# Kernel tuning notes

Hardware: AMD Instinct MI355X
Metric: run time of the kernel (lower is better)

The kernel has to match this reference:

```python
"""Two post-norm (DeepNorm) hybrid layers of a flow-matching backbone over latent tokens.

Inputs:
  x      (BATCH, SEQ, D_MODEL)      noisy latent tokens, flattened grid t -> (t // GRID_W, t % GRID_W)
  c      (BATCH, D_MODEL)           per-sample conditioning vector (timestep + pooled condition)
  ctx    (BATCH, CTX_LEN, D_MODEL)  context tokens, an un-noised prefix passing through the same layers
  c_ctx  (D_MODEL,)                 learned constant conditioning vector used for the context tokens
  per-layer parameters stacked on a leading DEPTH axis.
Output:
  (BATCH, SEQ, D_MODEL) latent stream after DEPTH layers.

Each layer: adaLN modulation -> one combined input projection whose columns are split among three
parallel head groups (multi-head latent attention, differential attention, chunked spatial-gating MLP)
-> concatenation -> one output projection -> gated DeepNorm post-LayerNorm residual -> gated MLP with a
centred depthwise convolution -> gated DeepNorm post-LayerNorm residual.
Latent queries attend in one softmax over all context keys plus all latent keys; context queries attend to
context keys only. Context tokens carry no position; latent tokens use 2-D axial rotary positions.
"""
import math
import jax
import jax.numpy as jnp
from jax import lax

D_MODEL = 1024
BATCH = 2
SEQ = 8192
DEPTH = 2

CTX_LEN = 256
GRID_W = 64
D_MIX = D_MODEL
MLA_HEADS = 4
MLA_W = D_MIX // 2
MLA_DV = MLA_W // MLA_HEADS
MLA_NOPE = 128
MLA_ROPE = 64
Q_LORA = 384
KV_LORA = 256
DIFF_HEADS = 4
DIFF_W = D_MIX // 4
DIFF_DV = DIFF_W // DIFF_HEADS
DIFF_DQK = DIFF_DV // 2
CHUNK_W = D_MIX - MLA_W - DIFF_W
CHUNK_GROUPS = 4
CHUNK_GW = CHUNK_W // CHUNK_GROUPS
CHUNK = 128
D_FF = 2816
CONV_W = 3
Q_BLOCK = 128
ROPE_BASE = 10000.0
EPS = 1e-6
DN_ALPHA = (2 * DEPTH) ** 0.25
DN_BETA = (8 * DEPTH) ** -0.25
MLA_SCALE = (MLA_NOPE + MLA_ROPE) ** -0.5
DIFF_SCALE = DIFF_DQK ** -0.5
IN_SPLITS = [Q_LORA,
             Q_LORA + KV_LORA,
             Q_LORA + KV_LORA + MLA_ROPE,
             Q_LORA + KV_LORA + MLA_ROPE + DIFF_W,
             Q_LORA + KV_LORA + MLA_ROPE + 2 * DIFF_W,
             Q_LORA + KV_LORA + MLA_ROPE + 3 * DIFF_W]
IN_W = Q_LORA + KV_LORA + MLA_ROPE + 3 * DIFF_W + 2 * CHUNK_W


PARAM_NAMES = ["ada_w", "ada_b", "w_in", "mla_gq", "mla_wuq", "mla_gkv", "mla_wukv",
               "diff_lq1", "diff_lk1", "diff_lq2", "diff_lk2", "diff_subln_g",
               "sgu_ln_g", "sgu_ln_b", "sgu_ws", "sgu_bs", "w_o", "ln1_g", "ln1_b",
               "ffn_wup", "ffn_convw", "ffn_convb", "ffn_wdown", "ln2_g", "ln2_b"]


def layer_norm(x, g, b):
    xf = x.astype(jnp.float32)
    mu = jnp.mean(xf, -1, keepdims=True)
    var = jnp.mean(jnp.square(xf - mu), -1, keepdims=True)
    return ((xf - mu) * lax.rsqrt(var + EPS)).astype(x.dtype) * g + b


def rms_norm(x, g):
    xf = x.astype(jnp.float32)
    return (xf * lax.rsqrt(jnp.mean(xf * xf, -1, keepdims=True) + EPS)).astype(x.dtype) * g


def rope_1d(x, pos):
    n = x.shape[-1] // 2
    inv = ROPE_BASE ** (-jnp.arange(n, dtype=jnp.float32) / n)
    ang = pos.astype(jnp.float32)[:, None] * inv[None, :]
    cos = jnp.cos(ang)[None, :, None, :].astype(x.dtype)
    sin = jnp.sin(ang)[None, :, None, :].astype(x.dtype)
    x1, x2 = x[..., :n], x[..., n:]
    return jnp.concatenate([x1 * cos - x2 * sin, x2 * cos + x1 * sin], -1)


def axial_rope(x, rows, cols):
    half = x.shape[-1] // 2
    return jnp.concatenate([rope_1d(x[..., :half], rows), rope_1d(x[..., half:], cols)], -1)


def attention(q, k, v, scale):
    B, Sq, H, Dk = q.shape
    Dv = v.shape[-1]
    nblk = Sq // Q_BLOCK
    qb = jnp.moveaxis(q.reshape(B, nblk, Q_BLOCK, H, Dk), 1, 0)

    def one_block(qblk):
        s = jnp.einsum('bqhd,bkhd->bhqk', qblk, k).astype(jnp.float32) * scale
        p = jax.nn.softmax(s, axis=-1).astype(v.dtype)
        return jnp.einsum('bhqk,bkhd->bqhd', p, v)

    o = lax.map(one_block, qb)
    return jnp.moveaxis(o, 0, 1).reshape(B, Sq, H, Dv)


def project_stream(z, p, rows, cols):
    B, S, _ = z.shape
    if rows is None:
        rot = lambda t: t
    else:
        rot = lambda t: axial_rope(t, rows, cols)
    q_lat, kv_lat, k_r, dq, dk, dv, zch = jnp.split(z, IN_SPLITS, axis=-1)
    qm = (rms_norm(q_lat, p["mla_gq"]) @ p["mla_wuq"]).reshape(B, S, MLA_HEADS, MLA_NOPE + MLA_ROPE)
    qm = jnp.concatenate([qm[..., :MLA_NOPE], rot(qm[..., MLA_NOPE:])], -1)
    kvm = (rms_norm(kv_lat, p["mla_gkv"]) @ p["mla_wukv"]).reshape(B, S, MLA_HEADS, MLA_NOPE + MLA_DV)
    kr = rot(k_r[:, :, None, :])
    km = jnp.concatenate([kvm[..., :MLA_NOPE], jnp.broadcast_to(kr, (B, S, MLA_HEADS, MLA_ROPE))], -1)
    vm = kvm[..., MLA_NOPE:]

    def two_maps(t):
        t = t.reshape(B, S, DIFF_HEADS, 2, DIFF_DQK)
        return rot(jnp.swapaxes(t, 2, 3).reshape(B, S, 2 * DIFF_HEADS, DIFF_DQK))

    qd = two_maps(dq)
    kd = two_maps(dk)
    vd = jnp.tile(dv.reshape(B, S, DIFF_HEADS, DIFF_DV), (1, 1, 2, 1))
    return qm, km, vm, qd, kd, vd, zch


def chunk_mix(z, p):
    z = jax.nn.gelu(z)
    u, v = jnp.split(z, 2, axis=-1)
    v = layer_norm(v, p["sgu_ln_g"], p["sgu_ln_b"])
    B, S, _ = v.shape
    vg = v.reshape(B, S // CHUNK, CHUNK, CHUNK_GROUPS, CHUNK_GW)
    mixed = jnp.einsum('gpq,bnqgc->bnpgc', p["sgu_ws"], vg) + p["sgu_bs"].T[None, None, :, :, None]
    return u * mixed.reshape(B, S, CHUNK_W)


def mixer(h, hc, rows, cols, p, layer_idx, need_ctx):
    qm, km, vm, qd, kd, vd, zch = project_stream(h @ p["w_in"], p, rows, cols)
    qmc, kmc, vmc, qdc, kdc, vdc, zchc = project_stream(hc @ p["w_in"], p, None, None)
    lam_init = 0.8 - 0.6 * math.exp(-0.3 * layer_idx)
    lam = (jnp.exp(jnp.sum(p["diff_lq1"] * p["diff_lk1"]))
           - jnp.exp(jnp.sum(p["diff_lq2"] * p["diff_lk2"])) + lam_init)

    def merge(o_m, o_d, z_c):
        Bn, Sn = o_m.shape[:2]
        d = o_d[:, :, :DIFF_HEADS] - lam * o_d[:, :, DIFF_HEADS:]
        d = rms_norm(d, p["diff_subln_g"]) * (1.0 - lam_init)
        y = jnp.concatenate([o_m.reshape(Bn, Sn, MLA_W), d.reshape(Bn, Sn, DIFF_W), chunk_mix(z_c, p)], -1)
        return y @ p["w_o"]

    o_m = attention(qm, jnp.concatenate([kmc, km], 1), jnp.concatenate([vmc, vm], 1), MLA_SCALE)
    o_d = attention(qd, jnp.concatenate([kdc, kd], 1), jnp.concatenate([vdc, vd], 1), DIFF_SCALE)
    y = merge(o_m, o_d, zch)
    yc = None
    if need_ctx:
        yc = merge(attention(qmc, kmc, vmc, MLA_SCALE), attention(qdc, kdc, vdc, DIFF_SCALE), zchc)
    return y, yc


def dwconv3(h, w, b):
    hp = jnp.pad(h, ((0, 0), (1, 1), (0, 0)))
    return hp[:, :-2] * w[0] + hp[:, 1:-1] * w[1] + hp[:, 2:] * w[2] + b


def conv_ffn(h, p):
    u = dwconv3(h @ p["ffn_wup"], p["ffn_convw"], p["ffn_convb"])
    gate, val = jnp.split(u, 2, axis=-1)
    return (jax.nn.silu(gate) * val) @ p["ffn_wdown"]


def layer(x, xc, mod, modc, rows, cols, p, layer_idx, need_ctx):
    sh1, sc1, g1, sh2, sc2, g2 = jnp.split(mod, 6, axis=-1)
    csh1, csc1, cg1, csh2, csc2, cg2 = jnp.split(modc, 6, axis=-1)
    y, yc = mixer(x * (1.0 + sc1) + sh1, xc * (1.0 + csc1) + csh1, rows, cols, p, layer_idx, need_ctx)
    x = layer_norm(DN_ALPHA * x + g1 * y, p["ln1_g"], p["ln1_b"])
    x = layer_norm(DN_ALPHA * x + g2 * conv_ffn(x * (1.0 + sc2) + sh2, p), p["ln2_g"], p["ln2_b"])
    if need_ctx:
        xc = layer_norm(DN_ALPHA * xc + cg1 * yc, p["ln1_g"], p["ln1_b"])
        xc = layer_norm(DN_ALPHA * xc + cg2 * conv_ffn(xc * (1.0 + csc2) + csh2, p), p["ln2_g"], p["ln2_b"])
    return x, xc


def setup_inputs(seed: int = 0) -> dict:
    key = jax.random.key(seed)
    ks = iter(jax.random.split(key, 40))
    f32 = jnp.float32
    nrm = lambda shape, s: jax.random.normal(next(ks), shape, f32) * s
    gain = lambda shape: 1.0 + nrm(shape, 0.02)
    L = DEPTH
    return {
        "x": nrm((BATCH, SEQ, D_MODEL), 1.0),
        "c": nrm((BATCH, D_MODEL), 1.0),
        "ctx": nrm((BATCH, CTX_LEN, D_MODEL), 1.0),
        "c_ctx": nrm((D_MODEL,), 1.0),
        "ada_w": nrm((L, D_MODEL, 6 * D_MODEL), 0.5 * D_MODEL ** -0.5),
        "ada_b": nrm((L, 6 * D_MODEL), 0.02),
        "w_in": nrm((L, D_MODEL, IN_W), D_MODEL ** -0.5),
        "mla_gq": gain((L, Q_LORA)),
        "mla_wuq": nrm((L, Q_LORA, MLA_HEADS * (MLA_NOPE + MLA_ROPE)), Q_LORA ** -0.5),
        "mla_gkv": gain((L, KV_LORA)),
        "mla_wukv": nrm((L, KV_LORA, MLA_HEADS * (MLA_NOPE + MLA_DV)), KV_LORA ** -0.5),
        "diff_lq1": nrm((L, DIFF_DQK), 0.1),
        "diff_lk1": nrm((L, DIFF_DQK), 0.1),
        "diff_lq2": nrm((L, DIFF_DQK), 0.1),
        "diff_lk2": nrm((L, DIFF_DQK), 0.1),
        "diff_subln_g": gain((L, DIFF_DV)),
        "sgu_ln_g": gain((L, CHUNK_W)),
        "sgu_ln_b": nrm((L, CHUNK_W), 0.02),
        "sgu_ws": nrm((L, CHUNK_GROUPS, CHUNK, CHUNK), CHUNK ** -0.5),
        "sgu_bs": gain((L, CHUNK_GROUPS, CHUNK)),
        "w_o": nrm((L, D_MIX, D_MODEL), DN_BETA * D_MIX ** -0.5),
        "ln1_g": gain((L, D_MODEL)),
        "ln1_b": nrm((L, D_MODEL), 0.02),
        "ffn_wup": nrm((L, D_MODEL, 2 * D_FF), D_MODEL ** -0.5),
        "ffn_convw": nrm((L, CONV_W, 2 * D_FF), CONV_W ** -0.5),
        "ffn_convb": nrm((L, 2 * D_FF), 0.01),
        "ffn_wdown": nrm((L, D_FF, D_MODEL), DN_BETA * D_FF ** -0.5),
        "ln2_g": gain((L, D_MODEL)),
        "ln2_b": nrm((L, D_MODEL), 0.02),
    }


def reference(x, c, ctx, c_ctx, ada_w, ada_b, w_in, mla_gq, mla_wuq, mla_gkv, mla_wukv,
              diff_lq1, diff_lk1, diff_lq2, diff_lk2, diff_subln_g, sgu_ln_g, sgu_ln_b, sgu_ws, sgu_bs,
              w_o, ln1_g, ln1_b, ffn_wup, ffn_convw, ffn_convb, ffn_wdown, ln2_g, ln2_b):
    S = x.shape[1]
    ROWS = S // GRID_W
    rows = jnp.repeat(jnp.arange(ROWS, dtype=jnp.int32), GRID_W)
    cols = jnp.tile(jnp.arange(GRID_W, dtype=jnp.int32), ROWS)
    stacked = [ada_w, ada_b, w_in, mla_gq, mla_wuq, mla_gkv, mla_wukv,
               diff_lq1, diff_lk1, diff_lq2, diff_lk2, diff_subln_g,
               sgu_ln_g, sgu_ln_b, sgu_ws, sgu_bs, w_o, ln1_g, ln1_b,
               ffn_wup, ffn_convw, ffn_convb, ffn_wdown, ln2_g, ln2_b]
    s_c = jax.nn.silu(c)
    s_cc = jax.nn.silu(c_ctx)
    xc = ctx
    for l in range(DEPTH):
        p = {name: arr[l] for name, arr in zip(PARAM_NAMES, stacked)}
        mod = (s_c @ p["ada_w"] + p["ada_b"])[:, None, :]
        modc = (s_cc @ p["ada_w"] + p["ada_b"])[None, None, :]
        x, xc = layer(x, xc, mod, modc, rows, cols, p, l, l < DEPTH - 1)
    return x
```

## Files before the change

### kernel.hip

```cpp
#include <hip/hip_runtime.h>
#include <hip/hip_cooperative_groups.h>
#include <stdint.h>
#include <cstdio>
namespace cg = cooperative_groups;

typedef unsigned short bf16_t;
typedef short bf16x8 __attribute__((ext_vector_type(8)));
typedef float f32x16 __attribute__((ext_vector_type(16)));
typedef float f32x4 __attribute__((ext_vector_type(4)));
typedef float f32x2 __attribute__((ext_vector_type(2)));
typedef unsigned u32x4 __attribute__((ext_vector_type(4)));
typedef unsigned u32x2 __attribute__((ext_vector_type(2)));

constexpr int DM = 1024, NBATCH = 2, SEQ = 8192, CTX = 256, SB = SEQ + CTX  , T = NBATCH * SB  ;
constexpr int INW = 1984, DFF = 2816, NLAYER = 2;
constexpr int KP = 1088;
constexpr float EPS = 1e-6f;
constexpr float DN_ALPHA = 1.4142135623730951f;
constexpr float LOG2E = 1.4426950408889634f;
constexpr float QS_MLA = 0.07216878364870322f * LOG2E;
constexpr float QS_DIFF = 0.17677669529663687f * LOG2E;

constexpr size_t al256(size_t x) { return (x + 255) / 256 * 256; }
constexpr size_t W_IN = 0;
// ... 502 lines not shown
        float s = 0.f, ss = 0.f;
        for (int i = 0; i < 16; ++i) { const u32x4 w = *(const u32x4*)(rp + i * 8);
#pragma unroll
          for (int e = 0; e < 4; ++e) { const float a = bflo(w[e]), c = bfhi(w[e]); s += a + c; ss += a * a + c * c; } }
        s += __shfl_xor(s, 1); ss += __shfl_xor(ss, 1);
        const float mu = s * (1.f / 256.f); const float var = fmaxf(ss * (1.f / 256.f) - mu * mu, 0.f);
        if (hf == 0) { st[2 * r] = mu; st[2 * r + 1] = rsqrtf(var + EPS); }
      }
      __syncthreads();
      const bf16_t* Ws = wl + W_SG;
      for (int g = g0; g < g0 + 1; ++g) {
        {
          const int r = tid >> 2, q4 = tid & 3; const bf16_t* rp = zc + (size_t)(t0 + r) * 512 + 256 + g * 64 + q4 * 16;
          const float mu = st[2 * r], rs = st[2 * r + 1];
          const float* lg = pp->sgu_ln_g + l * 256 + g * 64 + q4 * 16; const float* lb = pp->sgu_ln_b + l * 256 + g * 64 + q4 * 16;
#pragma unroll
          for (int i = 0; i < 2; ++i) { const u32x4 w = *(const u32x4*)(rp + i * 8);
#pragma unroll
            for (int e = 0; e < 4; ++e) { const int c = i * 8 + 2 * e;
              vT[(q4 * 16 + c) * 136 + r] = f2bf((bflo(w[e]) - mu) * rs * lg[c] + lb[c]);
              vT[(q4 * 16 + c + 1) * 136 + r] = f2bf((bfhi(w[e]) - mu) * rs * lg[c + 1] + lb[c + 1]); } }
        }
        __syncthreads();
        if (wid < 4) {
          f32x16 a0 = {}, a1 = {};
          const bf16_t* wrow = Ws + ((size_t)g * 128 + 32 * wid + c31) * 128 + hi * 8;
#pragma unroll
          for (int ks = 0; ks < 8; ++ks) {
            const bf16x8 a = *(const bf16x8*)(wrow + ks * 16);
            const bf16x8 b0 = *(const bf16x8*)((const char*)vT + (c31) * 272 + ks * 32 + hi * 16);
            const bf16x8 b1 = *(const bf16x8*)((const char*)vT + (32 + c31) * 272 + ks * 32 + hi * 16);
            a0 = __builtin_amdgcn_mfma_f32_32x32x16_bf16(a, b0, a0, 0, 0, 0);
            a1 = __builtin_amdgcn_mfma_f32_32x32x16_bf16(a, b1, a1, 0, 0, 0);
          }
#pragma unroll
          for (int r = 0; r < 16; ++r) { const int pr = 32 * wid + crow(r, hi); const float bs = pp->sgu_bs[(l * 4 + g) * 128 + pr];
            const size_t t = (size_t)(t0 + pr);
            const float u0 = bf2f(zc[t * 512 + g * 64 + c31]), u1 = bf2f(zc[t * 512 + g * 64 + 32 + c31]);
            Y[t * KP + 768 + g * 64 + c31] = f2bf(u0 * (a0[r] + bs)); Y[t * KP + 768 + g * 64 + 32 + c31] = f2bf(u1 * (a1[r] + bs)); }
        }
        __syncthreads();
      }
    }
  }
}

__device__ __forceinline__ bf16x8 pack8(const f32x16& pv, int base) {
  u32x4 w; w[0] = cvtpk(pv[base], pv[base + 1]); w[1] = cvtpk(pv[base + 2], pv[base + 3]); w[2] = cvtpk(pv[base + 4], pv[base + 5]); w[3] = cvtpk(pv[base + 6], pv[base + 7]);
  return *(bf16x8*)&w;
}
__device__ __forceinline__ bf16x8 ld_vfrag(const char* base) { return *(const bf16x8*)base; }
__device__ __forceinline__ int kperm(int r) { return (r & ~12) | ((r & 4) << 1) | ((r & 8) >> 1); }

constexpr int MLA_KS = 400, MLA_KBYTES = 64 * MLA_KS, VT_S = 144, MLA_VBYTES = 128 * VT_S, MLA_STAGE = MLA_KBYTES + MLA_VBYTES;
constexpr int DF_KS = 144, DF_KBYTES = 64 * DF_KS, DF_VBYTES = 64 * VT_S, DF_STAGE = DF_KBYTES + DF_VBYTES;

template <int NKS>
__device__ __forceinline__ f32x16 qk_tile(const char* krow, const bf16x8* qf, const f32x16& negm) {
  f32x16 p = __builtin_amdgcn_mfma_f32_32x32x16_bf16(*(const bf16x8*)krow, qf[0], negm, 0, 0, 0);
#pragma unroll
  for (int ks = 1; ks < NKS; ++ks) p = __builtin_amdgcn_mfma_f32_32x32x16_bf16(*(const bf16x8*)(krow + ks * 32), qf[ks], p, 0, 0, 0);
  return p;
}
template <int NOB>
__device__ __forceinline__ void sm_pv(f32x16& p, const char* vrow, f32x16& negm, float& m, f32x16& lacc, f32x16* oT, bool first, f32x16* pend) {
  float pm = p[0];
#pragma unroll
  for (int r = 1; r < 16; ++r) pm = fmaxf(pm, p[r]);
  if (first || !__all(pm <= 8.f)) {
    const float pmx = fmaxf(pm, __shfl_xor(pm, 32));
    const float d = first ? pmx : fmaxf(pmx, 0.f);
    if (!first) { const float alpha = fexp2(-d); lacc *= alpha;
#pragma unroll
      for (int nb = 0; nb < NOB; ++nb) oT[nb] *= alpha; }
    m += d;
#pragma unroll
    for (int r = 0; r < 16; ++r) { negm[r] = -m; p[r] -= d; }
    if (pend) {
#pragma unroll
      for (int r = 0; r < 16; ++r) (*pend)[r] -= d; }
  }
#pragma unroll
  for (int r = 0; r < 16; ++r) p[r] = fexp2(p[r]);
  const bf16x8 pb0 = pack8(p, 0), pb1 = pack8(p, 8);
  const bf16x8 ones = {0x3F80, 0x3F80, 0x3F80, 0x3F80, 0x3F80, 0x3F80, 0x3F80, 0x3F80};
  lacc = __builtin_amdgcn_mfma_f32_32x32x16_bf16(ones, pb0, lacc, 0, 0, 0);
  lacc = __builtin_amdgcn_mfma_f32_32x32x16_bf16(ones, pb1, lacc, 0, 0, 0);
#pragma unroll
  for (int nb = 0; nb < NOB; ++nb) {
    oT[nb] = __builtin_amdgcn_mfma_f32_32x32x16_bf16(ld_vfrag(vrow + nb * 32 * VT_S), pb0, oT[nb], 0, 0, 0);
    oT[nb] = __builtin_amdgcn_mfma_f32_32x32x16_bf16(ld_vfrag(vrow + nb * 32 * VT_S + 32), pb1, oT[nb], 0, 0, 0);
  }
}

template <int NOB, int VS = VT_S>
__device__ __forceinline__ void sm_pv_sv(f32x16& p, const char* vrow, f32x16& negm, float& m, float& l, f32x16* oT, bool first) {
  float pm = p[0];
#pragma unroll
  for (int r = 1; r < 16; ++r) pm = fmaxf(pm, p[r]);
  if (first || !__all(pm <= 8.f)) {
    const float pmx = fmaxf(pm, __shfl_xor(pm, 32));
    const float d = first ? pmx : fmaxf(pmx, 0.f);
    if (!first) { const float alpha = fexp2(-d); l *= alpha;
#pragma unroll
      for (int nb = 0; nb < NOB; ++nb) oT[nb] *= alpha; }
    m += d;
#pragma unroll
    for (int r = 0; r < 16; ++r) { negm[r] = -m; p[r] -= d; }
  }
  float ps = 0.f;
#pragma unroll
  for (int r = 0; r < 16; ++r) { p[r] = fexp2(p[r]); ps += p[r]; }
  l += ps;
  const bf16x8 pb0 = pack8(p, 0), pb1 = pack8(p, 8);
#pragma unroll
  for (int nb = 0; nb < NOB; ++nb) {
    oT[nb] = __builtin_amdgcn_mfma_f32_32x32x16_bf16(ld_vfrag(vrow + nb * 32 * VS), pb0, oT[nb], 0, 0, 0);
    oT[nb] = __builtin_amdgcn_mfma_f32_32x32x16_bf16(ld_vfrag(vrow + nb * 32 * VS + 32), pb1, oT[nb], 0, 0, 0);
  }
}

template <int NOB>
__device__ __forceinline__ void sm_pv_valu(f32x16& p, const char* vrow, float& m, float& l, f32x16* oT, bool first) {
  float pm = p[0];
#pragma unroll
  for (int r = 1; r < 16; ++r) pm = fmaxf(pm, p[r]);
  if (first || !__all(pm <= m + 8.f)) {
    const float pmx = fmaxf(pm, __shfl_xor(pm, 32));
    const float mn = first ? pmx : fmaxf(m, pmx);
    if (!first) { const float alpha = fexp2(m - mn); l *= alpha;
#pragma unroll
      for (int nb = 0; nb < NOB; ++nb) oT[nb] *= alpha; }
    m = mn;
  }
  float ps = 0.f;
#pragma unroll
  for (int r = 0; r < 16; ++r) { p[r] = fexp2(p[r] - m); ps += p[r]; }
  l += ps;
  const bf16x8 pb0 = pack8(p, 0), pb1 = pack8(p, 8);
#pragma unroll
  for (int nb = 0; nb < NOB; ++nb) {
    oT[nb] = __builtin_amdgcn_mfma_f32_32x32x16_bf16(ld_vfrag(vrow + nb * 32 * VT_S), pb0, oT[nb], 0, 0, 0);
    oT[nb] = __builtin_amdgcn_mfma_f32_32x32x16_bf16(ld_vfrag(vrow + nb * 32 * VT_S + 32), pb1, oT[nb], 0, 0, 0);
  }
}

__device__ __forceinline__ void attn_mla_item(PP pp, int b, int h, int tq0, int NT, char* lds) {
  const bf16_t* Qm = (const bf16_t*)(pp->ws + OFF_QM); const bf16_t* Km = (const bf16_t*)(pp->ws + OFF_KM); const bf16_t* Kr = (const bf16_t*)(pp->ws + OFF_KR);
  const bf16_t* VmT = (const bf16_t*)(pp->ws + OFF_VMT) + (size_t)(b * 4 + h) * 128 * SB; bf16_t* Y = (bf16_t*)(pp->ws + OFF_Y);
  const int tid = get_tid(), lane = tid & 63, wid = tid >> 6, c31 = lane & 31, hi = lane >> 5;
  const int tk0 = b * SB;
  bf16x8 qf[12];
  { const bf16_t* qp = Qm + (size_t)(tq0 + 32 * wid + c31) * 768 + h * 192 + hi * 8;
#pragma unroll
    for (int ks = 0; ks < 12; ++ks) qf[ks] = *(const bf16x8*)(qp + ks * 16); }
  f32x16 oT[4];
#pragma unroll
  for (int nb = 0; nb < 4; ++nb)
#pragma unroll
    for (int r = 0; r < 16; ++r) oT[nb][r] = 0.f;
  float m = 0.f, l = 0.f; f32x16 negm;
#pragma unroll
  for (int r = 0; r < 16; ++r) negm[r] = 0.f;
  u32x4 rk0, rk1, rk2, rv0, rv1;
  int kkey[3], kc[3];
#pragma unroll
  for (int i = 0; i < 3; ++i) { const int id = tid + 512 * i; kkey[i] = id / 24; kc[i] = id % 24; }
  const int vdv0 = tid >> 3, vkc = tid & 7;
#define A_KSRC(i, key0) (kc[i] < 16 ? Km + (size_t)(tk0 + (key0) + kkey[i]) * 512 + h * 128 + kc[i] * 8 : Kr + (size_t)(tk0 + (key0) + kkey[i]) * 64 + (kc[i] - 16) * 8)
#define A_LOAD(key0) do { rk0 = *(const u32x4*)A_KSRC(0, key0); rk1 = *(const u32x4*)A_KSRC(1, key0); rk2 = *(const u32x4*)A_KSRC(2, key0); \
    rv0 = *(const u32x4*)(VmT + (size_t)vdv0 * SB + (key0) + vkc * 8); rv1 = *(const u32x4*)(VmT + (size_t)(vdv0 + 64) * SB + (key0) + vkc * 8); } while (0)
#define A_STORE(s) do { char* kb_ = lds + (s) * MLA_STAGE; char* vb_ = kb_ + MLA_KBYTES; \
    *(u32x4*)(kb_ + kkey[0] * MLA_KS + kc[0] * 16) = rk0; *(u32x4*)(kb_ + kkey[1] * MLA_KS + kc[1] * 16) = rk1; *(u32x4*)(kb_ + kkey[2] * MLA_KS + kc[2] * 16) = rk2; \
    { char* d_ = vb_ + vdv0 * VT_S + vkc * 16; *(u32x4*)d_ = rv0; *(u32x4*)(d_ + 64 * VT_S) = rv1; } } while (0)
  A_LOAD(0); A_STORE(0); __syncthreads();
  for (int t = 0; t < NT; ++t) {
    const int s = t & 1;
    if (t + 1 < NT) A_LOAD((t + 1) * 64);
    const char* kb = lds + s * MLA_STAGE; const char* vb = kb + MLA_KBYTES;
    const char* ka = kb + kperm(c31) * MLA_KS + hi * 16; const char* va = vb + c31 * VT_S + hi * 16;
    f32x16 pa = qk_tile<12>(ka, qf, negm);
    sm_pv_sv<4>(pa, va, negm, m, l, oT, t == 0);
    f32x16 pbb = qk_tile<12>(ka + 32 * MLA_KS, qf, negm);
    sm_pv_sv<4>(pbb, va + 64, negm, m, l, oT, false);
    if (t + 1 < NT) A_STORE(s ^ 1);
    __syncthreads();
  }
#undef A_KSRC
#undef A_LOAD
#undef A_STORE
  l += __shfl_xor(l, 32);
  const float il = 1.f / l;
  bf16_t* yp = Y + (size_t)(tq0 + 32 * wid + c31) * KP + h * 128;
#pragma unroll
  for (int nb = 0; nb < 4; ++nb)
#pragma unroll
    for (int i4 = 0; i4 < 4; ++i4) { u32x2 w; w[0] = cvtpk(oT[nb][4 * i4] * il, oT[nb][4 * i4 + 1] * il); w[1] = cvtpk(oT[nb][4 * i4 + 2] * il, oT[nb][4 * i4 + 3] * il);
      *(u32x2*)(yp + 32 * nb + 8 * i4 + 4 * hi) = w; }
}

constexpr int MD_K = 64 * 384, MD_STAGE = MD_K + 128 * 128;
__device__ __forceinline__ void attn_mla_item_dma(PP pp, int b, int h, int tq0, int NT, char* lds) {
  const bf16_t* Qm = (const bf16_t*)(pp->ws + OFF_QM); const bf16_t* Km = (const bf16_t*)(pp->ws + OFF_KM); const bf16_t* Kr = (const bf16_t*)(pp->ws + OFF_KR);
  const bf16_t* VmT = (const bf16_t*)(pp->ws + OFF_VMT) + (size_t)(b * 4 + h) * 128 * SB; bf16_t* Y = (bf16_t*)(pp->ws + OFF_Y);
  const int tid = get_tid(), lane = tid & 63, wid = tid >> 6, c31 = lane & 31, hi = lane >> 5;
  const int tk0 = b * SB;
  bf16x8 qf[12];
  { const bf16_t* qp = Qm + (size_t)(tq0 + 32 * wid + c31) * 768 + h * 192 + hi * 8;
#pragma unroll
    for (int ks = 0; ks < 12; ++ks) qf[ks] = *(const bf16x8*)(qp + ks * 16); }
  f32x16 oT[4];
#pragma unroll
  for (int nb = 0; nb < 4; ++nb)
#pragma unroll
    for (int r = 0; r < 16; ++r) oT[nb][r] = 0.f;
  float m = 0.f, l = 0.f; f32x16 negm;
#pragma unroll
  for (int r = 0; r < 16; ++r) negm[r] = 0.f;
  const bf16_t* kp0; const bf16_t* kp1; const bf16_t* kp2; int ks0, ks1, ks2;
#define MD_KPTR(i, P, S) do { const int sl_ = tid + 512 * (i), key_ = sl_ / 24, pc_ = sl_ % 24, c_ = (pc_ & ~7) | ((pc_ & 7) ^ ((key_ >> 1) & 7)); \
    if (c_ < 16) { P = Km + (size_t)(tk0 + key_) * 512 + h * 128 + c_ * 8; S = 512; } else { P = Kr + (size_t)(tk0 + key_) * 64 + (c_ - 16) * 8; S = 64; } } while (0)
  MD_KPTR(0, kp0, ks0); MD_KPTR(1, kp1, ks1); MD_KPTR(2, kp2, ks2);
#undef MD_KPTR
  const int vdv = tid >> 3, vc = (tid & 7) ^ ((vdv >> 1) & 7);
  const bf16_t* vp0 = VmT + (size_t)vdv * SB + vc * 8; const bf16_t* vp1 = vp0 + (size_t)64 * SB;
#define MD_DMA(gp, lp) __builtin_amdgcn_global_load_lds((const unsigned*)(gp), (__attribute__((address_space(3))) unsigned*)(lp), 16, 0, 0)
#define MD_ISSUE(st, key0) do { char* sb_ = lds + (st) * MD_STAGE + tid * 16; \
    MD_DMA(kp0 + (size_t)(key0) * ks0, sb_); MD_DMA(kp1 + (size_t)(key0) * ks1, sb_ + 8192); MD_DMA(kp2 + (size_t)(key0) * ks2, sb_ + 16384); \
    MD_DMA(vp0 + (key0), sb_ + MD_K); MD_DMA(vp1 + (key0), sb_ + MD_K + 8192); } while (0)
  const int kr = kperm(c31), fk = (kr >> 1) & 7, gk = fk >> 1, ek = (hi ^ (fk & 1)) << 4;
  const int ko0 = kr * 384 + (((0 ^ gk) << 5) | ek), ko1 = kr * 384 + (((1 ^ gk) << 5) | ek), ko2 = kr * 384 + (((2 ^ gk) << 5) | ek), ko3 = kr * 384 + (((3 ^ gk) << 5) | ek);
  const int fv = (c31 >> 1) & 7, gv = fv >> 1, ev = (hi ^ (fv & 1)) << 4;
  const int vo0 = c31 * 128 + (((0 ^ gv) << 5) | ev), vo1 = c31 * 128 + (((1 ^ gv) << 5) | ev), vo2 = c31 * 128 + (((2 ^ gv) << 5) | ev), vo3 = c31 * 128 + (((3 ^ gv) << 5) | ev);
#define MD_QK(P, KB) do { P = __builtin_amdgcn_mfma_f32_32x32x16_bf16(*(const bf16x8*)((KB) + ko0), qf[0], negm, 0, 0, 0); \
    P = __builtin_amdgcn_mfma_f32_32x32x16_bf16(*(const bf16x8*)((KB) + ko1), qf[1], P, 0, 0, 0); \
    P = __builtin_amdgcn_mfma_f32_32x32x16_bf16(*(const bf16x8*)((KB) + ko2), qf[2], P, 0, 0, 0); \
    P = __builtin_amdgcn_mfma_f32_32x32x16_bf16(*(const bf16x8*)((KB) + ko3), qf[3], P, 0, 0, 0); \
    P = __builtin_amdgcn_mfma_f32_32x32x16_bf16(*(const bf16x8*)((KB) + 128 + ko0), qf[4], P, 0, 0, 0); \
    P = __builtin_amdgcn_mfma_f32_32x32x16_bf16(*(const bf16x8*)((KB) + 128 + ko1), qf[5], P, 0, 0, 0); \
    P = __builtin_amdgcn_mfma_f32_32x32x16_bf16(*(const bf16x8*)((KB) + 128 + ko2), qf[6], P, 0, 0, 0); \
    P = __builtin_amdgcn_mfma_f32_32x32x16_bf16(*(const bf16x8*)((KB) + 128 + ko3), qf[7], P, 0, 0, 0); \
    P = __builtin_amdgcn_mfma_f32_32x32x16_bf16(*(const bf16x8*)((KB) + 256 + ko0), qf[8], P, 0, 0, 0); \
    P = __builtin_amdgcn_mfma_f32_32x32x16_bf16(*(const bf16x8*)((KB) + 256 + ko1), qf[9], P, 0, 0, 0); \
    P = __builtin_amdgcn_mfma_f32_32x32x16_bf16(*(const bf16x8*)((KB) + 256 + ko2), qf[10], P, 0, 0, 0); \
    P = __builtin_amdgcn_mfma_f32_32x32x16_bf16(*(const bf16x8*)((KB) + 256 + ko3), qf[11], P, 0, 0, 0); } while (0)
#define MD_SMPV(P, VB, VO_A, VO_B, FIRST) do { \
    float pm_ = P[0]; _Pragma("unroll") for (int r = 1; r < 16; ++r) pm_ = fmaxf(pm_, P[r]); \
    if ((FIRST) || !__all(pm_ <= 8.f)) { const float pmx_ = fmaxf(pm_, __shfl_xor(pm_, 32)); const float d_ = (FIRST) ? pmx_ : fmaxf(pmx_, 0.f); \
      if (!(FIRST)) { const float al_ = fexp2(-d_); l *= al_; _Pragma("unroll") for (int nb = 0; nb < 4; ++nb) oT[nb] *= al_; } \
      m += d_; _Pragma("unroll") for (int r = 0; r < 16; ++r) { negm[r] = -m; P[r] -= d_; } } \
    float ps_ = 0.f; _Pragma("unroll") for (int r = 0; r < 16; ++r) { P[r] = fexp2(P[r]); ps_ += P[r]; } l += ps_; \
    const bf16x8 pb0_ = pack8(P, 0), pb1_ = pack8(P, 8); \
    _Pragma("unroll") for (int nb = 0; nb < 4; ++nb) oT[nb] = __builtin_amdgcn_mfma_f32_32x32x16_bf16(*(const bf16x8*)((VB) + nb * 4096 + (VO_A)), pb0_, oT[nb], 0, 0, 0); \
    _Pragma("unroll") for (int nb = 0; nb < 4; ++nb) oT[nb] = __builtin_amdgcn_mfma_f32_32x32x16_bf16(*(const bf16x8*)((VB) + nb * 4096 + (VO_B)), pb1_, oT[nb], 0, 0, 0); } while (0)
  MD_ISSUE(0, 0);
  if (NT > 1) MD_ISSUE(1, 64);
  int st = 0, st2 = 2;
  for (int t = 0; t < NT; ++t) {
    if (t + 1 < NT) asm volatile("s_waitcnt vmcnt(5)" ::: "memory"); else asm volatile("s_waitcnt vmcnt(0)" ::: "memory");
    __builtin_amdgcn_s_barrier();
    if (t + 2 < NT) MD_ISSUE(st2, (t + 2) * 64);
    const char* kb = lds + st * MD_STAGE; const char* vb = kb + MD_K;
    f32x16 pa, pbb;
    MD_QK(pa, kb);
    MD_SMPV(pa, vb, vo0, vo1, t == 0);
    MD_QK(pbb, kb + 32 * 384);
    MD_SMPV(pbb, vb, vo2, vo3, false);
    st = st == 2 ? 0 : st + 1; st2 = st2 == 2 ? 0 : st2 + 1;
  }
#undef MD_DMA
#undef MD_ISSUE
#undef MD_QK
#undef MD_SMPV
  __syncthreads();
  l += __shfl_xor(l, 32);
  const float il = 1.f / l;
  bf16_t* yp = Y + (size_t)(tq0 + 32 * wid + c31) * KP + h * 128;
#pragma unroll
  for (int nb = 0; nb < 4; ++nb)
#pragma unroll
    for (int i4 = 0; i4 < 4; ++i4) { u32x2 w; w[0] = cvtpk(oT[nb][4 * i4] * il, oT[nb][4 * i4 + 1] * il); w[1] = cvtpk(oT[nb][4 * i4 + 2] * il, oT[nb][4 * i4 + 3] * il);
      *(u32x2*)(yp + 32 * nb + 8 * i4 + 4 * hi) = w; }
}

__device__ __forceinline__ void attn_diff_item(PP pp, int l, int b, int h, int tq0, int NT, float lam, float lam_init, char* lds) {
  const bf16_t* Qd = (const bf16_t*)(pp->ws + OFF_QD); const bf16_t* Kd = (const bf16_t*)(pp->ws + OFF_KD);
  const bf16_t* VdT = (const bf16_t*)(pp->ws + OFF_VDT) + (size_t)(b * 4 + h) * 64 * SB; bf16_t* Y = (bf16_t*)(pp->ws + OFF_Y);
  const int tid = get_tid(), lane = tid & 63, wid = tid >> 6, c31 = lane & 31, hi = lane >> 5;
  const int tk0 = b * SB;
  bf16x8 qf[2][2];
  { const bf16_t* qp = Qd + (size_t)(tq0 + 32 * wid + c31) * 256 + h * 64 + hi * 8;
#pragma unroll
    for (int mp = 0; mp < 2; ++mp)
#pragma unroll
      for (int ks = 0; ks < 2; ++ks) qf[mp][ks] = *(const bf16x8*)(qp + mp * 32 + ks * 16); }
  f32x16 oA[2], oB[2];
#pragma unroll
  for (int nb = 0; nb < 2; ++nb)
#pragma unroll
    for (int r = 0; r < 16; ++r) { oA[nb][r] = 0.f; oB[nb][r] = 0.f; }
  float mA = 0.f, mB = 0.f, lA = 0.f, lB = 0.f; f32x16 negA, negB;
#pragma unroll
  for (int r = 0; r < 16; ++r) { negA[r] = 0.f; negB[r] = 0.f; }
  constexpr int DV2S = 272, D2K = 128 * DF_KS, D2STAGE = D2K + 64 * DV2S;
  u32x4 rk, rk2, rv, rv2;
  const int kkey = tid >> 3, kch = tid & 7;
#define D_LOAD(key0) do { const bf16_t* kp_ = Kd + (size_t)(tk0 + (key0) + kkey) * 256 + h * 64 + kch * 8; rk = *(const u32x4*)kp_; rk2 = *(const u32x4*)(kp_ + 64 * 256); \
    const bf16_t* vp_ = VdT + (size_t)kkey * SB + (key0) + kch * 8; rv = *(const u32x4*)vp_; rv2 = *(const u32x4*)(vp_ + 64); } while (0)
#define D_STORE(s) do { char* kb_ = lds + (s) * D2STAGE; char* vb_ = kb_ + D2K; *(u32x4*)(kb_ + kkey * DF_KS + kch * 16) = rk; *(u32x4*)(kb_ + (kkey + 64) * DF_KS + kch * 16) = rk2; \
    *(u32x4*)(vb_ + kkey * DV2S + kch * 16) = rv; *(u32x4*)(vb_ + kkey * DV2S + 128 + kch * 16) = rv2; } while (0)
  const int NT2 = NT >> 1;
  D_LOAD(0); D_STORE(0); __syncthreads();
  for (int t = 0; t < NT2; ++t) {
    const int s = t & 1;
    if (t + 1 < NT2) D_LOAD((t + 1) * 128);
    const char* kb = lds + s * D2STAGE; const char* vb = kb + D2K;
#pragma unroll
    for (int sub = 0; sub < 2; ++sub) {
      const char* ka = kb + (kperm(c31) + 64 * sub) * DF_KS + hi * 16; const char* va = vb + c31 * DV2S + hi * 16 + 128 * sub;
      const bool f0 = (t == 0) && (sub == 0);
      f32x16 pA0 = qk_tile<2>(ka, qf[0], negA);
      f32x16 pB0 = qk_tile<2>(ka + 64, qf[1], negB);
      sm_pv_sv<2, DV2S>(pA0, va, negA, mA, lA, oA, f0);
      f32x16 pA1 = qk_tile<2>(ka + 32 * DF_KS, qf[0], negA);
      sm_pv_sv<2, DV2S>(pB0, va, negB, mB, lB, oB, f0);
      f32x16 pB1 = qk_tile<2>(ka + 32 * DF_KS + 64, qf[1], negB);
      sm_pv_sv<2, DV2S>(pA1, va + 64, negA, mA, lA, oA, false);
      sm_pv_sv<2, DV2S>(pB1, va + 64, negB, mB, lB, oB, false);
    }
    if (t + 1 < NT2) D_STORE(s ^ 1);
    __syncthreads();
  }
#undef D_LOAD
#undef D_STORE
  lA += __shfl_xor(lA, 32); lB += __shfl_xor(lB, 32);
  const float ia = 1.f / lA, ib = lam / lB;
  float ss = 0.f;
#pragma unroll
  for (int nb = 0; nb < 2; ++nb)
#pragma unroll
    for (int r = 0; r < 16; ++r) { const float d = oA[nb][r] * ia - oB[nb][r] * ib; oA[nb][r] = d; ss += d * d; }
  ss += __shfl_xor(ss, 32);
  const float rs = rsqrtf(ss * (1.f / 64.f) + EPS) * (1.f - lam_init);
  const float* g = pp->subln_g + l * 64;
  bf16_t* yp = Y + (size_t)(tq0 + 32 * wid + c31) * KP + 512 + h * 64;
#pragma unroll
  for (int nb = 0; nb < 2; ++nb)
#pragma unroll
    for (int i4 = 0; i4 < 4; ++i4) { const int dv = 32 * nb + 8 * i4 + 4 * hi; const f32x4 gg = *(const f32x4*)(g + dv);
      u32x2 w; w[0] = cvtpk(oA[nb][4 * i4] * rs * gg[0], oA[nb][4 * i4 + 1] * rs * gg[1]); w[1] = cvtpk(oA[nb][4 * i4 + 2] * rs * gg[2], oA[nb][4 * i4 + 3] * rs * gg[3]);
      *(u32x2*)(yp + dv) = w; }
}

__device__ __forceinline__ void phase_attn(PP pp, int l, bool need_ctx, char* lds) {
  const int n_items = 256 + (need_ctx ? 8 : 0);
  for (int it = get_bid(); it < n_items; it += gridDim.x) {
    const int bh = it & 7, b = bh >> 2, h = bh & 3; const bool lat = it < 256;
    attn_mla_item_dma(pp, b, h, lat ? b * SB + CTX + (it >> 3) * 256 : b * SB, lat ? SB / 64 : CTX / 64, lds);
  }
  float d1 = 0.f, d2 = 0.f;
#pragma unroll 1
  for (int i = 0; i < 32; ++i) { d1 += pp->lq1[l * 32 + i] * pp->lk1[l * 32 + i]; d2 += pp->lq2[l * 32 + i] * pp->lk2[l * 32 + i]; }
  const float lam_init = 0.8f - 0.6f * __expf(-0.3f * (float)l);
  const float lam = __expf(d1) - __expf(d2) + lam_init;
  for (int it = get_bid(); it < n_items + 8; it += gridDim.x) {
    if (it >= 256 && it < 264) continue;
    const int bh = it & 7, b = bh >> 2, h = bh & 3; const bool lat = it < 256;
    attn_diff_item(pp, l, b, h, lat ? b * SB + CTX + (it >> 3) * 256 : b * SB, lat ? SB / 64 : CTX / 64, lam, lam_init, lds);
  }
}

__device__ __forceinline__ void phase_res_gemm(PP pp, int l, const bf16_t* A, int K, int ld, const bf16_t* Bt, int gchunk, bool skip_ctx, char* lds) {
  const float* mod = (const float*)(pp->ws + OFF_MOD) + (size_t)l * 3 * 6144;
  const int tid = get_tid(), lane = tid & 63, c31 = lane & 31, hi = lane >> 5;
  float* ut = (float*)lds;
  for (int it0 = get_bid(); it0 < 64 * 4; it0 += gridDim.x) {
    const int it = gridDim.x == 256 ? (((it0 & 7) * 8 + (it0 >> 5)) << 2) + ((it0 >> 3) & 3) : it0;
    const int mi = it >> 2, nt2 = it & 3, mt = (mi >> 5) * 33 + 1 + (mi & 31), row0 = mt * 256, b = mt / 33;
    const float* gv = mod + (size_t)b * 6144 + gchunk * 1024;
    auto post = [&](int h) {
      const int cc = tid & 15, col = nt2 * 256 + h * 128 + cc * 8;
      const f32x4 g0 = *(const f32x4*)(gv + col), g1 = *(const f32x4*)(gv + col + 4);
#pragma unroll 2
      for (int i = 0; i < 8; ++i) {
        const int row = (tid >> 4) + 32 * i; const float* up = ut + row * 128 + cc * 8;
        float* xp = xrow(pp, row0 + row) + col;
        const f32x4 ua = *(const f32x4*)up, ub = *(const f32x4*)(up + 4);
        f32x4 xa = *(const f32x4*)xp, xb = *(const f32x4*)(xp + 4);
        xa = xa * DN_ALPHA + g0 * ua; xb = xb * DN_ALPHA + g1 * ub;
        *(f32x4*)xp = xa; *(f32x4*)(xp + 4) = xb;
      }
    };
    gemm_tile256b(A, ld, RowId{row0}, Bt, ld, nt2 * 256, K, lds, post);
  }
  if (!skip_ctx) {
    const float* gv = mod + (size_t)2 * 6144 + gchunk * 1024;
    const int Kc = K >> 2;
    for (int it = get_bid(); it < 64; it += gridDim.x) {
      const int sp = it & 3, nt = (it >> 2) & 7, row0 = (it >> 5) * 33 * 256;
      auto epi = [&](f32x16 (&acc)[2][2], int rbase, int cbase) {
#pragma unroll
        for (int mb = 0; mb < 2; ++mb)
#pragma unroll
          for (int nb = 0; nb < 2; ++nb) { const int col = cbase + 32 * nb + c31; const float g = gv[col];
#pragma unroll
            for (int r = 0; r < 16; ++r) atomicAdd(xrow(pp, row0 + rbase + 32 * mb + crow(r, hi)) + col, g * acc[mb][nb][r]); }
      };
      gemm_tile(A + sp * Kc, ld, RowId{row0}, Bt + sp * Kc, ld, nt * 128, Kc, lds, epi);
    }
  }
}

__device__ __forceinline__ void phase_ffn_up(PP pp, int l, char* lds) {
  const bf16_t* A = (const bf16_t*)(pp->ws + OFF_HMOD);
  const bf16_t* Bt = (const bf16_t*)(pp->ws + OFF_W) + (size_t)l * W_LAYER + W_UP;
  bf16_t* A2 = (bf16_t*)(pp->ws + OFF_A2);
  const float* cw = pp->ffn_convw + (size_t)l * 3 * 5632; const float* cb = pp->ffn_convb + (size_t)l * 5632;
  const int tid = get_tid(), lane = tid & 63, c31 = lane & 31, hi = lane >> 5;
  float* ut = (float*)lds;
  const bool xmap = gridDim.x == 256; const int xq = get_bid() & 7, xj = get_bid() >> 3;
  const int n_it = xmap ? 6 * 32 : 67 * 22;
  for (int it = xmap ? xj : get_bid(); it < n_it; it += xmap ? 32 : gridDim.x) {
    int mt, nt2;
    if (xmap) { mt = 4 * (it / 11) + (xq >> 1); nt2 = 11 * (xq & 1) + it % 11; if (mt >= 67) continue; }
    else { mt = it / 22; nt2 = it % 22; }
    const int o0 = mt * 254;
    auto post = [&](int h) {
      const int nt = 2 * nt2 + h;
    {
      const int fp = tid & 31, rg = tid >> 5, f = nt * 64 + 2 * fp;
      const int cg = (fp >> 4) * 64 + ((2 * fp) & 31), cv = cg + 32;
      const f32x2 wg0 = *(const f32x2*)(cw + f), wg1 = *(const f32x2*)(cw + 5632 + f), wg2 = *(const f32x2*)(cw + 2 * 5632 + f), bg = *(const f32x2*)(cb + f);
      const f32x2 wv0 = *(const f32x2*)(cw + DFF + f), wv1 = *(const f32x2*)(cw + 5632 + DFF + f), wv2 = *(const f32x2*)(cw + 2 * 5632 + DFF + f), bv = *(const f32x2*)(cb + DFF + f);
      int i0 = rg * 16; int i1 = i0 + 16; if (i0 < 1) i0 = 1; if (i1 > 255) i1 = 255;
      if (i1 > T - (o0 - 1)) i1 = T - (o0 - 1);
      f32x2 gp = *(const f32x2*)(ut + (i0 - 1) * 128 + cg), gc = *(const f32x2*)(ut + i0 * 128 + cg);
      f32x2 vp = *(const f32x2*)(ut + (i0 - 1) * 128 + cv), vc = *(const f32x2*)(ut + i0 * 128 + cv);
      int t = o0 - 1 + i0; int j = t % SB;
      bf16_t* dst = A2 + (size_t)t * DFF + f;
      for (int i = i0; i < i1; ++i) {
        const f32x2 gn = *(const f32x2*)(ut + (i + 1) * 128 + cg), vn = *(const f32x2*)(ut + (i + 1) * 128 + cv);
        f32x2 gate = wg1 * gc + bg, val = wv1 * vc + bv;
        if (j != 0 && j != CTX) { gate += wg0 * gp; val += wv0 * vp; }
        if (j != CTX - 1 && j != SB - 1) { gate += wg2 * gn; val += wv2 * vn; }
        *(unsigned*)dst = cvtpk(silu_f(gate[0]) * val[0], silu_f(gate[1]) * val[1]);
        dst += DFF; j = (j == SB - 1) ? 0 : j + 1;
        gp = gc; gc = gn; vp = vc; vc = vn;
      }
    }
    };
    gemm_tile256b(A, KP, RowHalo{o0 - 1}, Bt, KP, nt2 * 256, DM, lds, post);
  }
}


#define XB_TMO      128
#define XB_XCNT(j)  (256  + 64 * (j))
#define XB_XSUB(j)  (1280 + 64 * (j))
#define XB_XGEN(j)  (2304 + 64 * (j))
#define XB_TOP      3328
#define XB_TOPGEN   3392
#define XCD_BAR_WORDS 3456
#define XB_SPIN_CAP (1u << 18)
#define LAS __attribute__((address_space(3)))

__device__ __forceinline__ unsigned xb_ld(unsigned* p)              { return __hip_atomic_load(p, __ATOMIC_RELAXED, __HIP_MEMORY_SCOPE_AGENT); }
__device__ __forceinline__ unsigned xb_add(unsigned* p, unsigned v) { return __hip_atomic_fetch_add(p, v, __ATOMIC_RELAXED, __HIP_MEMORY_SCOPE_AGENT); }
__device__ __forceinline__ unsigned xb_xcc_id() { return (unsigned)__builtin_amdgcn_s_getreg((3 << 11) | 20) & 0xFu; }
#define XB_SPIN(cond, bar) do { unsigned _sp = 0; while (cond) { __builtin_amdgcn_s_sleep(1); \
    if ((++_sp & 255u) == 0u) { if (xb_ld(&(bar)[XB_TMO])) break; if (_sp > XB_SPIN_CAP) { atomicAdd(&(bar)[XB_TMO], 1u); break; } } } } while (0)

struct XcdBarrier {
    unsigned* bar; unsigned x;
    volatile LAS unsigned* st;
};

__device__ __forceinline__ XcdBarrier xcd_barrier_post(unsigned* bar, volatile LAS unsigned* st) {
    XcdBarrier b; b.bar = bar; b.x = xb_xcc_id(); b.st = st;
    if (get_tid() == 0) (void)xb_add(&bar[XB_XCNT(b.x)], 1u);
    return b;
}
__device__ __forceinline__ void xcd_barrier_complete(unsigned* bar, unsigned x, unsigned& nloc, unsigned& nx) {
    const unsigned G = gridDim.x * gridDim.y * gridDim.z;
    unsigned sum, cnt, mine, sp = 0u;
    for (;;) {
        sum = 0u; cnt = 0u; mine = 0u;
#pragma unroll
        for (unsigned j = 0; j < 16; ++j) { const unsigned c = xb_ld(&bar[XB_XCNT(j)]); sum += c; cnt += (c > 0u) ? 1u : 0u; mine = (j == x) ? c : mine; }
        if (sum == G) break;
        __builtin_amdgcn_s_sleep(1);
        if ((++sp & 255u) == 0u) { if (xb_ld(&bar[XB_TMO])) break; if (sp > XB_SPIN_CAP) { atomicAdd(&bar[XB_TMO], 1u); break; } }
    }
    nloc = mine > 0u ? mine : 1u; nx = cnt > 0u ? cnt : 1u;
}

__device__ __forceinline__ void xcd_barrier(const XcdBarrier& b) {
    asm volatile("s_waitcnt vmcnt(0)" ::: "memory");
    __syncthreads();
    if (get_tid() == 0) {
        unsigned* bar = b.bar;
        __builtin_amdgcn_s_waitcnt(0);
        unsigned nloc = b.st[0], nx = b.st[1];
        if (nloc == 0u) { xcd_barrier_complete(bar, b.x, nloc, nx); b.st[0] = nloc; b.st[1] = nx; }
        const unsigned old = xb_add(&bar[XB_XSUB(b.x)], 1u);
        const unsigned gen = old / nloc;
        if (old + 1u == (gen + 1u) * nloc) {
            __builtin_amdgcn_fence(__ATOMIC_RELEASE, "agent");
            asm volatile("s_waitcnt vmcnt(0)" ::: "memory");
            const unsigned og = xb_add(&bar[XB_TOP], 1u);
            const unsigned tg = og / nx;
            if (og + 1u == (tg + 1u) * nx) xb_add(&bar[XB_TOPGEN], 1u);
            else XB_SPIN(xb_ld(&bar[XB_TOPGEN]) == tg, bar);
            __builtin_amdgcn_fence(__ATOMIC_ACQUIRE, "agent");
            xb_add(&bar[XB_XGEN(b.x)], 1u);
            asm volatile("s_waitcnt vmcnt(0)" ::: "memory");
        } else {
            XB_SPIN(xb_ld(&bar[XB_XGEN(b.x)]) == gen, bar);
            __builtin_amdgcn_fence(__ATOMIC_ACQUIRE, "agent");
            asm volatile("s_waitcnt vmcnt(0)" ::: "memory");
        }
    }
    __syncthreads();
}

constexpr size_t OFF_BAR = OFF_END;
constexpr int LDS_XB = 3 * 49152 + 1024;
__device__ __forceinline__ void grid_bar(PP pp, char* lds) {
  XcdBarrier b; b.bar = (unsigned*)(pp->ws + OFF_BAR); b.x = xb_xcc_id(); b.st = (volatile LAS unsigned*)(lds + LDS_XB);
  xcd_barrier(b);
}
__global__ void __launch_bounds__(512) fwd_megakernel(Params p_arg) {
  extern __shared__ __attribute__((aligned(16))) char lds[];
  cg::grid_group grid = cg::this_grid();
  PP pp = (PP)__builtin_amdgcn_kernarg_segment_ptr();
  { const int t0_ = get_tid(); if (t0_ < 4) ((volatile LAS unsigned*)(lds + LDS_XB))[t0_] = 0u; }
  __syncthreads();
  (void)xcd_barrier_post((unsigned*)(pp->ws + OFF_BAR), (volatile LAS unsigned*)(lds + LDS_XB));
  grid.sync();
  phase0(launder(pp), lds);
  grid_bar(launder(pp), lds);
  row_pass(launder(pp), 0, nullptr, nullptr, 0, 0, 1, true, false, NLAYER > 1);
  grid_bar(launder(pp), lds);
#pragma unroll 1
  for (int l = 0; l < NLAYER; ++l) {
    const bool last = (l == NLAYER - 1);
    const bf16_t* wl = (const bf16_t*)(pp->ws + OFF_W) + (size_t)l * W_LAYER;
    phase_win(launder(pp), l, lds);
    grid_bar(launder(pp), lds);
    phase_up2(launder(pp), l, lds);
    grid_bar(launder(pp), lds);
    phase_attn(launder(pp), l, !last, lds);
    grid_bar(launder(pp), lds);
    phase_res_gemm(launder(pp), l, (const bf16_t*)(pp->ws + OFF_Y), 1024, KP, wl + W_O, 2, last, lds);
    grid_bar(launder(pp), lds);
    row_pass(launder(pp), 1, pp->ln1_g + l * DM, pp->ln1_b + l * DM, l, 3, 4, true, last, !last);
    grid_bar(launder(pp), lds);
    phase_ffn_up(launder(pp), l, lds);
    grid_bar(launder(pp), lds);
    phase_res_gemm(launder(pp), l, (const bf16_t*)(pp->ws + OFF_A2), DFF, DFF, wl + W_DN, 5, last, lds);
    grid_bar(launder(pp), lds);
    row_pass(launder(pp), 1, pp->ln2_g + l * DM, pp->ln2_b + l * DM, l + 1, 0, 1, !last, last, l + 2 < NLAYER);
    if (!last) grid_bar(launder(pp), lds);
  }
}

extern "C" void kernel_launch(void* const* d_in, const int* in_sizes, int n_in, void* d_out, int out_size, void* d_ws, size_t ws_size, hipStream_t stream) {
  static int grid_blocks = 0;
  if (!grid_blocks) {
    int dev = 0, cus = 0, per_cu = 0;
    hipGetDevice(&dev);
    hipDeviceGetAttribute(&cus, hipDeviceAttributeMultiprocessorCount, dev);
    hipFuncSetAttribute((const void*)fwd_megakernel, hipFuncAttributeMaxDynamicSharedMemorySize, LDS_BYTES);
    hipOccupancyMaxActiveBlocksPerMultiprocessor(&per_cu, fwd_megakernel, 512, LDS_BYTES);
    if (per_cu < 1) { fprintf(stderr, "occupancy query returned %d\n", per_cu); per_cu = 1; }
    if (per_cu > 1) per_cu = 1;
    grid_blocks = cus * per_cu;
  }
  Params p{};
  const float** f = (const float**)&p;
  for (int i = 0; i < 29; ++i) f[i] = (const float*)d_in[i];
  p.out = (float*)d_out; p.ws = (char*)d_ws;
  (void)hipMemsetAsync((char*)d_ws + OFF_BAR, 0, XCD_BAR_WORDS * sizeof(unsigned), stream);
  void* args[] = {&p};
  hipError_t e = hipLaunchCooperativeKernel((void*)fwd_megakernel, dim3(grid_blocks), dim3(512), args, LDS_BYTES, stream);
  if (e != hipSuccess) fprintf(stderr, "cooperative launch failed: %s (grid %d)\n", hipGetErrorString(e), grid_blocks);
}
```

Baseline: 2.716 ms.

## Use direct global-to-LDS DMA with triple buffering and XOR swizzle in differential attention

The differential-attention kernel now loads K and V tiles with global_load_lds straight into shared memory instead of staging them through registers. It keeps three stages in flight, waiting on vmcnt and a single barrier per step. Since padding can no longer prevent bank conflicts, the LDS layout is unpadded and XOR-swizzled, and read offsets are precomputed. This is meant to hide memory latency and cut register pressure and VGPR-to-LDS store traffic, at the cost of more LDS per block, which may reduce occupancy, and more fragile swizzle and wait-count logic.

New measurement: 2.708 ms. Within noise of the previous version (-0.3%).

```diff
diff --git a/kernel.hip b/kernel.hip
--- a/kernel.hip
+++ b/kernel.hip
@@ -828,37 +828,64 @@
   float mA = 0.f, mB = 0.f, lA = 0.f, lB = 0.f; f32x16 negA, negB;
 #pragma unroll
   for (int r = 0; r < 16; ++r) { negA[r] = 0.f; negB[r] = 0.f; }
-  constexpr int DV2S = 272, D2K = 128 * DF_KS, D2STAGE = D2K + 64 * DV2S;
-  u32x4 rk, rk2, rv, rv2;
-  const int kkey = tid >> 3, kch = tid & 7;
-#define D_LOAD(key0) do { const bf16_t* kp_ = Kd + (size_t)(tk0 + (key0) + kkey) * 256 + h * 64 + kch * 8; rk = *(const u32x4*)kp_; rk2 = *(const u32x4*)(kp_ + 64 * 256); \
-    const bf16_t* vp_ = VdT + (size_t)kkey * SB + (key0) + kch * 8; rv = *(const u32x4*)vp_; rv2 = *(const u32x4*)(vp_ + 64); } while (0)
-#define D_STORE(s) do { char* kb_ = lds + (s) * D2STAGE; char* vb_ = kb_ + D2K; *(u32x4*)(kb_ + kkey * DF_KS + kch * 16) = rk; *(u32x4*)(kb_ + (kkey + 64) * DF_KS + kch * 16) = rk2; \
-    *(u32x4*)(vb_ + kkey * DV2S + kch * 16) = rv; *(u32x4*)(vb_ + kkey * DV2S + 128 + kch * 16) = rv2; } while (0)
+  constexpr int DD_K = 128 * 128, DD_STAGE = DD_K + 64 * 256;
+  const int dkey = tid >> 3, dkc = (tid & 7) ^ ((dkey >> 1) & 7);
+  const bf16_t* kp0 = Kd + (size_t)(tk0 + dkey) * 256 + h * 64 + dkc * 8;
+  const int ddv = tid >> 4, dvc = (tid & 15) ^ (ddv & 15);
+  const bf16_t* vp0 = VdT + (size_t)ddv * SB + dvc * 8;
+#define DD_DMA(gp, lp) __builtin_amdgcn_global_load_lds((const unsigned*)(gp), (__attribute__((address_space(3))) unsigned*)(lp), 16, 0, 0)
+#define DD_ISSUE(st, key0) do { char* sb_ = lds + (st) * DD_STAGE + tid * 16; \
+    DD_DMA(kp0 + (size_t)(key0) * 256, sb_); DD_DMA(kp0 + (size_t)((key0) + 64) * 256, sb_ + 8192); \
+    DD_DMA(vp0 + (key0), sb_ + DD_K); DD_DMA(vp0 + (size_t)32 * SB + (key0), sb_ + DD_K + 8192); } while (0)
+  const int kr = kperm(c31), fk = (kr >> 1) & 7, gk = fk >> 1, ek = (hi ^ (fk & 1)) << 4;
+  const int ko0 = kr * 128 + (((0 ^ gk) << 5) | ek), ko1 = kr * 128 + (((1 ^ gk) << 5) | ek), ko2 = kr * 128 + (((2 ^ gk) << 5) | ek), ko3 = kr * 128 + (((3 ^ gk) << 5) | ek);
+  const int fv = c31 & 15, gv = fv >> 1, vbase = c31 * 256 + ((hi ^ (fv & 1)) << 4);
+  int vo[8];
+#pragma unroll
+  for (int i = 0; i < 8; ++i) vo[i] = vbase + ((i ^ gv) << 5);
+#define DD_QK(P, KB, OA_, OB_, Q0, Q1, SEED) do { P = __builtin_amdgcn_mfma_f32_32x32x16_bf16(*(const bf16x8*)((KB) + (OA_)), Q0, SEED, 0, 0, 0); \
+    P = __builtin_amdgcn_mfma_f32_32x32x16_bf16(*(const bf16x8*)((KB) + (OB_)), Q1, P, 0, 0, 0); } while (0)
+#define DD_SMPV(P, VB, VO_A, VO_B, FIRST, NEG, M_, L_, O_) do { \
+    float pm_ = P[0]; _Pragma("unroll") for (int r = 1; r < 16; ++r) pm_ = fmaxf(pm_, P[r]); \
+    if ((FIRST) || !__all(pm_ <= 8.f)) { const float pmx_ = fmaxf(pm_, __shfl_xor(pm_, 32)); const float d_ = (FIRST) ? pmx_ : fmaxf(pmx_, 0.f); \
+      if (!(FIRST)) { const float al_ = fexp2(-d_); L_ *= al_; O_[0] *= al_; O_[1] *= al_; } \
+      M_ += d_; _Pragma("unroll") for (int r = 0; r < 16; ++r) { NEG[r] = -M_; P[r] -= d_; } } \
+    float ps_ = 0.f; _Pragma("unroll") for (int r = 0; r < 16; ++r) { P[r] = fexp2(P[r]); ps_ += P[r]; } L_ += ps_; \
+    const bf16x8 pb0_ = pack8(P, 0), pb1_ = pack8(P, 8); \
+    O_[0] = __builtin_amdgcn_mfma_f32_32x32x16_bf16(*(const bf16x8*)((VB) + (VO_A)), pb0_, O_[0], 0, 0, 0); \
+    O_[1] = __builtin_amdgcn_mfma_f32_32x32x16_bf16(*(const bf16x8*)((VB) + 8192 + (VO_A)), pb0_, O_[1], 0, 0, 0); \
+    O_[0] = __builtin_amdgcn_mfma_f32_32x32x16_bf16(*(const bf16x8*)((VB) + (VO_B)), pb1_, O_[0], 0, 0, 0); \
+    O_[1] = __builtin_amdgcn_mfma_f32_32x32x16_bf16(*(const bf16x8*)((VB) + 8192 + (VO_B)), pb1_, O_[1], 0, 0, 0); } while (0)
   const int NT2 = NT >> 1;
-  D_LOAD(0); D_STORE(0); __syncthreads();
+  DD_ISSUE(0, 0);
+  if (NT2 > 1) DD_ISSUE(1, 128);
+  int st = 0, st2 = 2;
   for (int t = 0; t < NT2; ++t) {
-    const int s = t & 1;
-    if (t + 1 < NT2) D_LOAD((t + 1) * 128);
-    const char* kb = lds + s * D2STAGE; const char* vb = kb + D2K;
+    if (t + 1 < NT2) asm volatile("s_waitcnt vmcnt(4)" ::: "memory"); else asm volatile("s_waitcnt vmcnt(0)" ::: "memory");
+    __builtin_amdgcn_s_barrier();
+    if (t + 2 < NT2) DD_ISSUE(st2, (t + 2) * 128);
+    const char* kb = lds + st * DD_STAGE; const char* vb = kb + DD_K;
 #pragma unroll
     for (int sub = 0; sub < 2; ++sub) {
-      const char* ka = kb + (kperm(c31) + 64 * sub) * DF_KS + hi * 16; const char* va = vb + c31 * DV2S + hi * 16 + 128 * sub;
+      const char* k0 = kb + sub * 64 * 128; const char* k1 = k0 + 32 * 128;
       const bool f0 = (t == 0) && (sub == 0);
-      f32x16 pA0 = qk_tile<2>(ka, qf[0], negA);
-      f32x16 pB0 = qk_tile<2>(ka + 64, qf[1], negB);
-      sm_pv_sv<2, DV2S>(pA0, va, negA, mA, lA, oA, f0);
-      f32x16 pA1 = qk_tile<2>(ka + 32 * DF_KS, qf[0], negA);
-      sm_pv_sv<2, DV2S>(pB0, va, negB, mB, lB, oB, f0);
-      f32x16 pB1 = qk_tile<2>(ka + 32 * DF_KS + 64, qf[1], negB);
-      sm_pv_sv<2, DV2S>(pA1, va + 64, negA, mA, lA, oA, false);
-      sm_pv_sv<2, DV2S>(pB1, va + 64, negB, mB, lB, oB, false);
-    }
-    if (t + 1 < NT2) D_STORE(s ^ 1);
-    __syncthreads();
-  }
-#undef D_LOAD
-#undef D_STORE
+      f32x16 pA0, pB0, pA1, pB1;
+      DD_QK(pA0, k0, ko0, ko1, qf[0][0], qf[0][1], negA);
+      DD_QK(pB0, k0, ko2, ko3, qf[1][0], qf[1][1], negB);
+      DD_SMPV(pA0, vb, vo[4 * sub + 0], vo[4 * sub + 1], f0, negA, mA, lA, oA);
+      DD_QK(pA1, k1, ko0, ko1, qf[0][0], qf[0][1], negA);
+      DD_SMPV(pB0, vb, vo[4 * sub + 0], vo[4 * sub + 1], f0, negB, mB, lB, oB);
+      DD_QK(pB1, k1, ko2, ko3, qf[1][0], qf[1][1], negB);
+      DD_SMPV(pA1, vb, vo[4 * sub + 2], vo[4 * sub + 3], false, negA, mA, lA, oA);
+      DD_SMPV(pB1, vb, vo[4 * sub + 2], vo[4 * sub + 3], false, negB, mB, lB, oB);
+    }
+    st = st == 2 ? 0 : st + 1; st2 = st2 == 2 ? 0 : st2 + 1;
+  }
+#undef DD_DMA
+#undef DD_ISSUE
+#undef DD_QK
+#undef DD_SMPV
+  __syncthreads();
   lA += __shfl_xor(lA, 32); lB += __shfl_xor(lB, 32);
   const float ia = 1.f / lA, ib = lam / lB;
   float ss = 0.f;
```
